# Kernel tuning notes

Hardware: AMD Instinct MI355X
Metric: run time of the kernel (lower is better)

The kernel has to match this reference:

```python
import jax, jax.numpy as jnp
from jax import lax

D_MODEL = 1024
BATCH = 4
SEQ = 4096
DEPTH = 1
DEC_BATCH = 16
DEC_SEQ = 32
PAST_LEN = 4096

CHUNK = 64
N_HEADS = 16
Q_LORA = 256
KV_LORA = 128
NOPE_DIM = 64
ROPE_DIM = 32
V_DIM = 64
QK_DIM = NOPE_DIM + ROPE_DIM
ROPE_THETA = 10000.0
Q_BLOCK = 128
LRU_WIDTH = D_MODEL
LRU_BLOCKS = 8
LRU_BLOCK_W = LRU_WIDTH // LRU_BLOCKS
LRU_CONV_W = 4
RG_C = 8.0
D_FF = 2816
FFN_CONV_W = 3
EPS = 1e-6
N_IN = Q_LORA + KV_LORA + ROPE_DIM + LRU_WIDTH + 2 * D_MODEL
IN_SPLITS = (Q_LORA,
             Q_LORA + KV_LORA,
             Q_LORA + KV_LORA + ROPE_DIM,
             Q_LORA + KV_LORA + ROPE_DIM + LRU_WIDTH,
             Q_LORA + KV_LORA + ROPE_DIM + LRU_WIDTH + D_MODEL)


def rms_norm(x, g):
    xf = x.astype(jnp.float32)
    y = xf * lax.rsqrt(jnp.mean(xf * xf, axis=-1, keepdims=True) + EPS)
    return (y * g.astype(jnp.float32)).astype(x.dtype)


def rope_tables(pos):
    inv = ROPE_THETA ** (-jnp.arange(0, ROPE_DIM, 2, dtype=jnp.float32) / ROPE_DIM)
    ang = pos.astype(jnp.float32)[:, None] * inv[None, :]
    return jnp.cos(ang), jnp.sin(ang)


def apply_rope(x, cos, sin):
    half = x.shape[-1] // 2
    x1, x2 = x[..., :half], x[..., half:]
    c = cos.astype(x.dtype)
    s = sin.astype(x.dtype)
    return jnp.concatenate([x1 * c - x2 * s, x1 * s + x2 * c], axis=-1)


def causal_dwconv(x, buf, w, b):
    width = w.shape[0]
    t = x.shape[1]
    xc = jnp.concatenate([buf.astype(x.dtype), x], axis=1)
    y = xc[:, 0:t] * w[0]
    for j in range(1, width):
        y = y + xc[:, j:j + t] * w[j]
    return y + b, xc[:, xc.shape[1] - (width - 1):]


def chunk_causal_mla(q_nope, q_rope, k_nope, k_rope, v, q_pos, k_pos):
    b, t, h, _ = q_nope.shape
    qb = t if t <= Q_BLOCK else Q_BLOCK
    nb = t // qb
    scale = QK_DIM ** -0.5
    k_chunk = k_pos // CHUNK

    def to_blocks(a):
        return jnp.moveaxis(a.reshape((b, nb, qb) + a.shape[2:]), 1, 0)

    def one_block(args):
        qn, qr, qp = args
        s = (jnp.einsum('bqhd,bkhd->bhqk', qn, k_nope, preferred_element_type=jnp.float32)
             + jnp.einsum('bqhr,bkr->bhqk', qr, k_rope, preferred_element_type=jnp.float32))
        visible = k_chunk[None, :] <= (qp // CHUNK)[:, None]
        s = jnp.where(visible[None, None], s * scale, -jnp.inf)
        p = jax.nn.softmax(s, axis=-1).astype(v.dtype)
        return jnp.einsum('bhqk,bkhd->bqhd', p, v)

    o = lax.map(one_block, (to_blocks(q_nope), to_blocks(q_rope), q_pos.reshape(nb, qb)))
    return jnp.moveaxis(o, 0, 1).reshape(b, t, h * v.shape[-1])


def rg_lru(u, h0, w_rg, b_rg, w_ig, b_ig, lam):
    b, t, c = u.shape
    ub = u.reshape(b, t, LRU_BLOCKS, LRU_BLOCK_W)
    r = jax.nn.sigmoid(jnp.einsum('btnc,ncd->btnd', ub, w_rg).reshape(b, t, c) + b_rg)
    i = jax.nn.sigmoid(jnp.einsum('btnc,ncd->btnd', ub, w_ig).reshape(b, t, c) + b_ig)
    log_a = (-RG_C * r.astype(jnp.float32)) * jax.nn.softplus(-lam.astype(jnp.float32))
    a = jnp.exp(log_a)
    mult = jnp.sqrt(-jnp.expm1(2.0 * log_a))
    bt = mult * (i * u).astype(jnp.float32)
    bt = bt.at[:, 0].add(a[:, 0] * h0.astype(jnp.float32))

    def combine(left, right):
        a_l, b_l = left
        a_r, b_r = right
        return a_l * a_r, a_r * b_l + b_r

    _, h = lax.associative_scan(combine, (a, bt), axis=1)
    return h.astype(u.dtype), h[:, -1].astype(h0.dtype)


def hybrid_layer(x, q_pos, past_lat, past_kr, h0, lru_buf, ffn_buf,
                 g_mix_norm, w_in, g_q_a, w_q_b, g_kv_a, w_kv_b, g_qn, g_qr, g_kn, g_kr,
                 lru_conv_w, lru_conv_b, w_rg, b_rg, w_ig, b_ig, lru_lambda,
                 w_out, g_ffn_norm, w_up, ffn_conv_w, ffn_conv_b, w_down):
    b, t, _ = x.shape
    xn = rms_norm(x, g_mix_norm)
    z = xn @ w_in
    c_q, c_kv, k_r, u, gate_a, gate_b = jnp.split(z, IN_SPLITS, axis=-1)
    cos, sin = rope_tables(q_pos)
    q = (rms_norm(c_q, g_q_a) @ w_q_b).reshape(b, t, N_HEADS, QK_DIM)
    q_nope = rms_norm(q[..., :NOPE_DIM], g_qn)
    q_rope = apply_rope(rms_norm(q[..., NOPE_DIM:], g_qr), cos[:, None, :], sin[:, None, :])
    c_kv = rms_norm(c_kv, g_kv_a)
    k_r = apply_rope(rms_norm(k_r, g_kr), cos, sin)
    lat_all = jnp.concatenate([past_lat.astype(x.dtype), c_kv], axis=1)
    kr_all = jnp.concatenate([past_kr.astype(x.dtype), k_r], axis=1)
    n_k = lat_all.shape[1]
    kv = (lat_all @ w_kv_b).reshape(b, n_k, N_HEADS, NOPE_DIM + V_DIM)
    k_nope = rms_norm(kv[..., :NOPE_DIM], g_kn)
    v = kv[..., NOPE_DIM:]
    attn = chunk_causal_mla(q_nope, q_rope, k_nope, kr_all, v, q_pos,
                            jnp.arange(n_k, dtype=jnp.int32))
    u_c, lru_buf_new = causal_dwconv(u, lru_buf, lru_conv_w, lru_conv_b)
    rec, h_last = rg_lru(u_c, h0, w_rg, b_rg, w_ig, b_ig, lru_lambda)
    mixed = jax.nn.sigmoid(gate_a) * attn + jax.nn.sigmoid(gate_b) * rec
    x = x + mixed @ w_out
    up = rms_norm(x, g_ffn_norm) @ w_up
    up_c, ffn_buf_new = causal_dwconv(up, ffn_buf, ffn_conv_w, ffn_conv_b)
    gate, val = jnp.split(up_c, 2, axis=-1)
    x = x + (jax.nn.silu(gate) * val) @ w_down
    return x, (c_kv, k_r, h_last, lru_buf_new, ffn_buf_new)


def setup_inputs(seed: int = 0) -> dict:
    key = jax.random.key(seed)
    ks = jax.random.split(key, 40)
    f32 = jnp.float32

    def nrm(k, shape, scale):
        return jax.random.normal(k, shape, f32) * scale

    def gain(k, shape):
        return 1.0 + 0.01 * jax.random.normal(k, shape, f32)

    a0 = jax.random.uniform(ks[29], (DEPTH, LRU_WIDTH), f32, minval=0.9, maxval=0.999)
    return {
        'x_prompt': nrm(ks[0], (BATCH, SEQ, D_MODEL), 1.0),
        'x_sample': nrm(ks[1], (DEC_BATCH, DEC_SEQ, D_MODEL), 1.0),
        'cache_kv_latent': nrm(ks[2], (DEPTH, DEC_BATCH, PAST_LEN, KV_LORA), 1.0),
        'cache_k_rope': nrm(ks[3], (DEPTH, DEC_BATCH, PAST_LEN, ROPE_DIM), 1.0),
        'state_lru_h': nrm(ks[4], (DEPTH, DEC_BATCH, LRU_WIDTH), 0.5),
        'state_lru_conv': nrm(ks[5], (DEPTH, DEC_BATCH, LRU_CONV_W - 1, LRU_WIDTH), 1.0),
        'state_ffn_conv': nrm(ks[6], (DEPTH, DEC_BATCH, FFN_CONV_W - 1, 2 * D_FF), 1.0),
        'g_mix_norm': gain(ks[7], (DEPTH, D_MODEL)),
        'w_in': nrm(ks[8], (DEPTH, D_MODEL, N_IN), D_MODEL ** -0.5),
        'g_q_a': gain(ks[9], (DEPTH, Q_LORA)),
        'w_q_b': nrm(ks[10], (DEPTH, Q_LORA, N_HEADS * QK_DIM), Q_LORA ** -0.5),
        'g_kv_a': gain(ks[11], (DEPTH, KV_LORA)),
        'w_kv_b': nrm(ks[12], (DEPTH, KV_LORA, N_HEADS * (NOPE_DIM + V_DIM)), KV_LORA ** -0.5),
        'g_qn': gain(ks[13], (DEPTH, NOPE_DIM)),
        'g_qr': gain(ks[14], (DEPTH, ROPE_DIM)),
        'g_kn': gain(ks[15], (DEPTH, NOPE_DIM)),
        'g_kr': gain(ks[16], (DEPTH, ROPE_DIM)),
        'lru_conv_w': nrm(ks[17], (DEPTH, LRU_CONV_W, LRU_WIDTH), LRU_CONV_W ** -0.5),
        'lru_conv_b': nrm(ks[18], (DEPTH, LRU_WIDTH), 0.01),
        'w_rg': nrm(ks[19], (DEPTH, LRU_BLOCKS, LRU_BLOCK_W, LRU_BLOCK_W), LRU_BLOCK_W ** -0.5),
        'b_rg': nrm(ks[20], (DEPTH, LRU_WIDTH), 0.01),
        'w_ig': nrm(ks[21], (DEPTH, LRU_BLOCKS, LRU_BLOCK_W, LRU_BLOCK_W), LRU_BLOCK_W ** -0.5),
        'b_ig': nrm(ks[22], (DEPTH, LRU_WIDTH), 0.01),
        'lru_lambda': jnp.log(a0) - jnp.log1p(-a0),
        'w_out': nrm(ks[23], (DEPTH, D_MODEL, D_MODEL), D_MODEL ** -0.5),
        'g_ffn_norm': gain(ks[24], (DEPTH, D_MODEL)),
        'w_up': nrm(ks[25], (DEPTH, D_MODEL, 2 * D_FF), D_MODEL ** -0.5),
        'ffn_conv_w': nrm(ks[26], (DEPTH, FFN_CONV_W, 2 * D_FF), FFN_CONV_W ** -0.5),
        'ffn_conv_b': nrm(ks[27], (DEPTH, 2 * D_FF), 0.01),
        'w_down': nrm(ks[28], (DEPTH, D_FF, D_MODEL), D_FF ** -0.5),
    }


def reference(x_prompt, x_sample, cache_kv_latent, cache_k_rope, state_lru_h, state_lru_conv,
              state_ffn_conv, g_mix_norm, w_in, g_q_a, w_q_b, g_kv_a, w_kv_b, g_qn, g_qr, g_kn, g_kr,
              lru_conv_w, lru_conv_b, w_rg, b_rg, w_ig, b_ig, lru_lambda, w_out, g_ffn_norm,
              w_up, ffn_conv_w, ffn_conv_b, w_down):
    bp, tp = x_prompt.shape[0], x_prompt.shape[1]
    ts = x_sample.shape[1]
    past = cache_kv_latent.shape[2]
    dt = x_prompt.dtype
    pos_p = jnp.arange(tp, dtype=jnp.int32)
    pos_s = past + jnp.arange(ts, dtype=jnp.int32)
    yp, ys = x_prompt, x_sample
    p_states = [[], [], [], [], []]
    s_states = [[], [], [], [], []]
    for l in range(DEPTH):
        lp = (g_mix_norm[l], w_in[l], g_q_a[l], w_q_b[l], g_kv_a[l], w_kv_b[l], g_qn[l], g_qr[l],
              g_kn[l], g_kr[l], lru_conv_w[l], lru_conv_b[l], w_rg[l], b_rg[l], w_ig[l], b_ig[l],
              lru_lambda[l], w_out[l], g_ffn_norm[l], w_up[l], ffn_conv_w[l], ffn_conv_b[l], w_down[l])
        yp, st_p = hybrid_layer(yp, pos_p,
                                jnp.zeros((bp, 0, KV_LORA), dt), jnp.zeros((bp, 0, ROPE_DIM), dt),
                                jnp.zeros((bp, LRU_WIDTH), dt),
                                jnp.zeros((bp, LRU_CONV_W - 1, LRU_WIDTH), dt),
                                jnp.zeros((bp, FFN_CONV_W - 1, 2 * D_FF), dt), *lp)
        ys, st_s = hybrid_layer(ys, pos_s, cache_kv_latent[l], cache_k_rope[l], state_lru_h[l],
                                state_lru_conv[l], state_ffn_conv[l], *lp)
        for j in range(5):
            p_states[j].append(st_p[j])
            s_states[j].append(st_s[j])
    p_lat, p_kr, p_h, p_conv, p_ffn = [jnp.stack(s, axis=0) for s in p_states]
    s_lat, s_kr, s_h, s_conv, s_ffn = [jnp.stack(s, axis=0) for s in s_states]
    return (yp, ys, p_lat, p_kr, p_h, p_conv, p_ffn, s_lat, s_kr, s_h, s_conv, s_ffn)
```

## Files before the change

kernel.hip:

```cpp
#include <hip/hip_runtime.h>
#include <cstdio>
#include <cstdint>

#ifndef MK_LAUNCHES
#define MK_LAUNCHES 1
#endif

#define LAS __attribute__((address_space(3)))
#define DI __device__ __forceinline__
typedef unsigned short bf16_t;
typedef short bf16x8 __attribute__((ext_vector_type(8)));
typedef short s16x4 __attribute__((ext_vector_type(4)));
typedef float f32x4 __attribute__((ext_vector_type(4)));
typedef float f32x2 __attribute__((ext_vector_type(2)));
typedef float f32x16 __attribute__((ext_vector_type(16)));
typedef unsigned u32x4 __attribute__((ext_vector_type(4)));
typedef unsigned u32x2 __attribute__((ext_vector_type(2)));
typedef __bf16 bf16x2_t __attribute__((ext_vector_type(2)));

constexpr int DM = 1024, PB = 4, PT = 4096, SB = 16, ST = 32, PAST = 4096;
constexpr int MP = PB * PT, MS = SB * ST, MT = MP + MS;
constexpr int NH = 16, QL = 256, KVL = 128, NOPE = 64, ROPE = 32, QKD = 96;
constexpr int DFF = 2816, NUP = 2 * DFF;
constexpr int SKEYS = PAST + ST;
// ... 737 lines not shown
    for (int i = gt; i < SKEYS * 16; i += NGT) { const int pos = i >> 4, k = i & 15;
        const float inv = exp2f(-(float)k * (13.287712379549449f / 16.0f));
        const double rev = (double)((float)pos * inv) * 0.15915494309189535;
        const float fr_ = (float)(rev - floor(rev));
        ((f32x2*)(ws + WS_TAB))[i] = (f32x2){__builtin_amdgcn_cosf(fr_), __builtin_amdgcn_sinf(fr_)}; }
}

template <int GR>
DI void conv_rows(Frame& F, const int m0, const int c, const bf16_t* u, const float* cw, const float* cb, const float* cst) {
    const int t0 = m0 < MP ? (m0 & (PT - 1)) : ((m0 - MP) & (ST - 1)); const int T = m0 < MP ? PT : ST;
    u32x4 ux[GR + 3];
#pragma unroll
    for (int i = 0; i < GR + 3; ++i) { const int row = (t0 == 0 && i < 3) ? m0 : m0 - 3 + i;
        ux[i] = *(const u32x4*)(u + (size_t)row * DM + c); }
    float x[GR + 3][8];
#pragma unroll
    for (int i = 0; i < GR + 3; ++i) { const u32x4 w = ux[i];
        x[i][0] = bflo(w.x); x[i][1] = bfhi(w.x); x[i][2] = bflo(w.y); x[i][3] = bfhi(w.y); x[i][4] = bflo(w.z); x[i][5] = bfhi(w.z); x[i][6] = bflo(w.w); x[i][7] = bfhi(w.w); }
    if (t0 == 0) {
#pragma unroll
        for (int i = 0; i < 3; ++i) {
            if (m0 >= MP) { const float* sp = cst + ((size_t)((m0 - MP) >> 5) * 3 + i) * DM + c; const f32x4 a = *(const f32x4*)sp, b = *(const f32x4*)(sp + 4);
                x[i][0] = a[0]; x[i][1] = a[1]; x[i][2] = a[2]; x[i][3] = a[3]; x[i][4] = b[0]; x[i][5] = b[1]; x[i][6] = b[2]; x[i][7] = b[3]; }
            else {
#pragma unroll
                for (int e = 0; e < 8; ++e) x[i][e] = 0.f; } } }
    f32x4 w0[4], w1[4];
#pragma unroll
    for (int j = 0; j < 4; ++j) { w0[j] = *(const f32x4*)(cw + j * DM + c); w1[j] = *(const f32x4*)(cw + j * DM + c + 4); }
    const f32x4 b0 = *(const f32x4*)(cb + c), b1 = *(const f32x4*)(cb + c + 4);
    bf16_t* ucp = (bf16_t*)(F.ws + WS_UC);
#pragma unroll
    for (int r = 0; r < GR; ++r) { const int m = m0 + r, t = t0 + r;
        float y[8];
#pragma unroll
        for (int e = 0; e < 4; ++e) { y[e] = b0[e]; y[4 + e] = b1[e]; }
#pragma unroll
        for (int j = 0; j < 4; ++j)
#pragma unroll
            for (int e = 0; e < 4; ++e) { y[e] += w0[j][e] * x[r + j][e]; y[4 + e] += w1[j][e] * x[r + j][4 + e]; }
        u32x4 w; w.x = cvtpk(y[0], y[1]); w.y = cvtpk(y[2], y[3]); w.z = cvtpk(y[4], y[5]); w.w = cvtpk(y[6], y[7]);
        *(u32x4*)(ucp + (size_t)m * DM + c) = w;
        if (t >= T - 3) { float* oc = m < MP ? F.out + O_PCONV + ((size_t)(m >> 12) * 3 + (t - (T - 3))) * DM : F.out + O_SCONV + ((size_t)((m - MP) >> 5) * 3 + (t - (T - 3))) * DM;
            *(f32x4*)(oc + c) = (f32x4){x[r + 3][0], x[r + 3][1], x[r + 3][2], x[r + 3][3]}; *(f32x4*)(oc + c + 4) = (f32x4){x[r + 3][4], x[r + 3][5], x[r + 3][6], x[r + 3][7]}; } }
}
DI void conv_own_units(Frame& F, const pg8::StaticOrder& S) {
    const int tid = F.wave * 64 + fresh_lane();
    const bf16_t* u = (const bf16_t*)(F.out + O_Y); const float* cw = F.in(17); const float* cb = F.in(18); const float* cst = F.in(5);
    pg8::Unit un;
    for (int i = 0; S.next(i, un); ++i) conv_rows<8>(F, un.pm * 256 + (tid >> 4) * 8, un.pn * 128 + (tid & 15) * 8, u, cw, cb, cst);
    asm volatile("s_waitcnt vmcnt(0)" ::: "memory"); __syncthreads();
}

DI void lru_small(Frame& F) {
    const int lane = fresh_lane(), wid = F.wave, l15 = lane & 15, kq = lane >> 4;
    const bf16_t* uc = (const bf16_t*)(F.ws + WS_UC); const bf16_t* wl = (const bf16_t*)(F.ws + WS_WLRU);
    bf16_t* la = (bf16_t*)(F.ws + WS_LA); bf16_t* bt = (bf16_t*)(F.ws + WS_BT);
    const float* b_rg = F.in(20); const float* b_ig = F.in(22); const float* sp8 = (const float*)(F.ws + WS_SP8);
    for (int task = F.bid; task < (MS / 16) * 8; task += F.G) {
        const int rbk = task >> 3, blk = task & 7;
        if (wid == 0) conv_rows<4>(F, MP + rbk * 16 + (lane >> 4) * 4, blk * 128 + (lane & 15) * 8, (const bf16_t*)(F.out + O_Y), F.in(17), F.in(18), F.in(5));
        asm volatile("s_waitcnt vmcnt(0)" ::: "memory"); __syncthreads();
        const bf16_t* ap = uc + (size_t)(MP + rbk * 16 + l15) * DM + blk * 128 + 8 * kq;
        const bf16_t* bp = wl + (size_t)(blk * 256 + 16 * wid + l15) * 128 + 8 * kq;
        bf16x8 a[4], br[4], bi[4];
#pragma unroll
        for (int s = 0; s < 4; ++s) { a[s] = *(const bf16x8*)(ap + 32 * s); br[s] = *(const bf16x8*)(bp + 32 * s); bi[s] = *(const bf16x8*)(bp + (size_t)128 * 128 + 32 * s); }
        f32x4 cr = (f32x4){0.f, 0.f, 0.f, 0.f}, ci = cr;
#pragma unroll
        for (int s = 0; s < 4; ++s) { cr = __builtin_amdgcn_mfma_f32_16x16x32_bf16(a[s], br[s], cr, 0, 0, 0); ci = __builtin_amdgcn_mfma_f32_16x16x32_bf16(a[s], bi[s], ci, 0, 0, 0); }
        const int ch = blk * 128 + ((16 * wid + l15) & ~31) + dperm((16 * wid + l15) & 31, 0);
        const float brg = b_rg[ch], big = b_ig[ch], sp = sp8[ch];
#pragma unroll
        for (int r = 0; r < 4; ++r) { const size_t row = (size_t)MP + rbk * 16 + 4 * kq + r;
            const float uv = bf2f(uc[row * DM + ch]);
            const float rg = sigmoidf_(cr[r] + brg), ig = sigmoidf_(ci[r] + big);
            const float loga = rg * sp, m2 = 1.0f - __builtin_amdgcn_exp2f(2.0f * loga * LOG2E);
            la[row * DM + ch] = (bf16_t)(cvtpk(loga * LOG2E, 0.f) & 0xffffu);
            bt[row * DM + ch] = (bf16_t)(cvtpk(sqrtf(m2) * ig * uv, 0.f) & 0xffffu); }
    }
}

DI void scan_local_own(Frame& F, const pg8::StaticOrder& S) {
    const bf16_t* la = (const bf16_t*)(F.ws + WS_LA); const bf16_t* bt = (const bf16_t*)(F.ws + WS_BT);
    float* Ap = (float*)(F.ws + WS_AGG); float* Bp = Ap + PB * 64 * DM;
    const int tid = F.wave * 64 + fresh_lane();
    asm volatile("s_waitcnt vmcnt(0)" ::: "memory"); __syncthreads();
    pg8::Unit u;
    for (int i = 0; S.next(i, u); i += 2) {
        pg8::Unit v = u; const int which = tid >> 8; bool have = true;
        if (which == 1) have = S.next(i + 1, v);
        if (have) { const int seg4 = (tid >> 6) & 3, cp = v.pn * 64 + (tid & 63);
            const int row0 = v.pm * 256 + seg4 * 64, b = row0 >> 12, seg = (row0 & (PT - 1)) >> 6; const size_t base = (size_t)row0 * DM + 2 * cp;
            float A0 = 1.f, A1 = 1.f, H0 = 0.f, H1 = 0.f;
#pragma unroll 8
            for (int t = 0; t < 64; ++t) { const unsigned lw = *(const unsigned*)(la + base + (size_t)t * DM), bw = *(const unsigned*)(bt + base + (size_t)t * DM);
                const float a0 = __builtin_amdgcn_exp2f(bflo(lw)), a1 = __builtin_amdgcn_exp2f(bfhi(lw)); H0 = a0 * H0 + bflo(bw); H1 = a1 * H1 + bfhi(bw); A0 *= a0; A1 *= a1; }
            *(f32x2*)(Ap + ((size_t)b * 64 + seg) * DM + 2 * cp) = (f32x2){A0, A1}; *(f32x2*)(Bp + ((size_t)b * 64 + seg) * DM + 2 * cp) = (f32x2){H0, H1}; }
    }
}
constexpr int SCAN_EXTRA0 = (MT / 256) * 6 - 256;
DI void p5_scan_apply(Frame& F) {
    const bf16_t* la = (const bf16_t*)(F.ws + WS_LA); const bf16_t* bt = (const bf16_t*)(F.ws + WS_BT); bf16_t* gates = (bf16_t*)(F.ws + WS_GATES);
    const float* Ap = (const float*)(F.ws + WS_AGG); const float* Bp = Ap + PB * 64 * DM;
    const int NP = PB * 64 * 512, NS = SB * 512;
    const int tid = F.wave * 64 + fresh_lane();
    for (int it = 0;; ++it) {
        int idx;
        if (F.G == 256) { if (it == 0) idx = (F.bid >> 6) * 32768 + (((F.bid & 63) + 8 * F.wave) & 63) * 512 + tid;
            else if (it == 1 && F.bid >= SCAN_EXTRA0 && F.bid < SCAN_EXTRA0 + NS / NTHREADS) idx = NP + (F.bid - SCAN_EXTRA0) * NTHREADS + tid; else break; }
        else { idx = F.bid * NTHREADS + tid + it * F.G * NTHREADS; if (idx >= NP + NS) break; }
        float H0, H1; size_t row0; int nsteps; float* oh = nullptr; int cp;
        if (idx < NP) { cp = idx & 511; const int seg = (idx >> 9) & 63, b = idx >> 15; H0 = 0.f; H1 = 0.f;
            for (int s0 = 0; s0 < seg; s0 += 8) {
                f32x2 a[8], h[8];
#pragma unroll
                for (int q = 0; q < 8; ++q) { const int si = s0 + q < 63 ? s0 + q : 63; a[q] = *(const f32x2*)(Ap + ((size_t)b * 64 + si) * DM + 2 * cp); h[q] = *(const f32x2*)(Bp + ((size_t)b * 64 + si) * DM + 2 * cp); }
#pragma unroll
                for (int q = 0; q < 8; ++q) if (s0 + q < seg) { H0 = a[q][0] * H0 + h[q][0]; H1 = a[q][1] * H1 + h[q][1]; } }
            row0 = (size_t)b * PT + seg * 64; nsteps = 64; if (seg == 63) oh = F.out + O_PH + (size_t)b * DM + 2 * cp; }
        else { const int j = idx - NP; cp = j & 511; const int b = j >> 9; const f32x2 h = *(const f32x2*)(F.in(4) + (size_t)b * DM + 2 * cp); H0 = h[0]; H1 = h[1];
            row0 = (size_t)MP + b * ST; nsteps = ST; oh = F.out + O_SH + (size_t)b * DM + 2 * cp; }
        for (int t0 = 0; t0 < nsteps; t0 += 8) {
            unsigned lw[8], bw[8], gv[8];
#pragma unroll
            for (int t = 0; t < 8; ++t) { const size_t r = row0 + t0 + t; lw[t] = *(const unsigned*)(la + r * DM + 2 * cp); bw[t] = *(const unsigned*)(bt + r * DM + 2 * cp); gv[t] = *(const unsigned*)(gates + r * 2048 + 1024 + 2 * cp); }
#pragma unroll
            for (int t = 0; t < 8; ++t) { H0 = __builtin_amdgcn_exp2f(bflo(lw[t])) * H0 + bflo(bw[t]); H1 = __builtin_amdgcn_exp2f(bfhi(lw[t])) * H1 + bfhi(bw[t]); gv[t] = cvtpk(bflo(gv[t]) * H0, bfhi(gv[t]) * H1); }
#pragma unroll
            for (int t = 0; t < 8; ++t) *(unsigned*)(gates + (row0 + t0 + t) * 2048 + 1024 + 2 * cp) = gv[t];
        }
        if (oh) *(f32x2*)oh = (f32x2){H0, H1};
    }
}

struct FinOut {
    const float* xs; bf16_t* xmb; float* ssrow;
    DI void operator()(int row, int cb, int col, f32x4 sum, int lane) const {
        col = (col & ~31) + dperm(col & 31, 0);
        const size_t m = (size_t)MP + row; const f32x4 v = *(const f32x4*)(xs + (size_t)row * DM + col) + sum;
        u32x2 w; w.x = cvtpk(v[0], v[1]); w.y = cvtpk(v[2], v[3]); *(u32x2*)(xmb + (m + 2) * DM + col) = w;
        float ss = (v[0] * v[0] + v[1] * v[1]) + (v[2] * v[2] + v[3] * v[3]);
        ss += __shfl_xor(ss, 1); ss += __shfl_xor(ss, 2); ss += __shfl_xor(ss, 4); ss += __shfl_xor(ss, 8);
        if ((lane & 15) == 0) (void)__hip_atomic_fetch_add(ssrow + m + 2, ss, __ATOMIC_RELAXED, __HIP_MEMORY_SCOPE_AGENT); }
};
struct FinDown {
    const bf16_t* xmb; float* y;
    DI void operator()(int row, int cb, int col, f32x4 sum, int lane) const { const size_t m = (size_t)MP + row; const u32x2 w = *(const u32x2*)(xmb + (m + 2) * DM + col);
        *(f32x4*)(y + m * DM + col) = (f32x4){bflo(w.x), bfhi(w.x), bflo(w.y), bfhi(w.y)} + sum; }
};
template <int STEPS, class Fin>
DI void small_gemm(Frame& F, const bf16_t* A, int lda, const bf16_t* Bt, int ldb, const Fin& fin) {
    LAS char* lds = (LAS char*)F.lds;
    const int lane = fresh_lane(), wid = F.wave, tid = wid * 64 + lane, r32 = lane & 31, hi = lane >> 5;
    constexpr int BATCH = (STEPS % 11 == 0) ? 11 : 8;
    static_assert(STEPS % BATCH == 0, "small_gemm batch");
    for (int u = F.bid; u < (MS / 32) * 16; u += F.G) {
        const int rb = u >> 4, cb = u & 15;
        const bf16_t* ap = A + (size_t)(rb * 32 + r32) * lda + wid * STEPS * 16 + 8 * hi;
        const bf16_t* bp0 = Bt + (size_t)(cb * 64 + r32) * ldb + wid * STEPS * 16 + 8 * hi;
        const bf16_t* bp1 = bp0 + (size_t)32 * ldb;
        f32x16 acc0, acc1;
#pragma unroll
        for (int r = 0; r < 16; ++r) { acc0[r] = 0.f; acc1[r] = 0.f; }
        for (int s0 = 0; s0 < STEPS; s0 += BATCH) {
            bf16x8 a[BATCH], b0[BATCH], b1[BATCH];
#pragma unroll
            for (int s = 0; s < BATCH; ++s) { a[s] = *(const bf16x8*)(ap + (s0 + s) * 16); b0[s] = *(const bf16x8*)(bp0 + (s0 + s) * 16); b1[s] = *(const bf16x8*)(bp1 + (s0 + s) * 16); }
#pragma unroll
            for (int s = 0; s < BATCH; ++s) { acc0 = MFMA32(a[s], b0[s], acc0); acc1 = MFMA32(a[s], b1[s], acc1); }
        }
        LAS float* ob = (LAS float*)lds + wid * 2048;
#pragma unroll
        for (int r = 0; r < 16; ++r) { const int row = crow(r, hi); ob[row * 64 + r32] = acc0[r]; ob[row * 64 + 32 + r32] = acc1[r]; }
        __syncthreads();
        { const int row = tid >> 4, c4 = (tid & 15) * 4; f32x4 sum = (f32x4){0.f, 0.f, 0.f, 0.f};
#pragma unroll
          for (int w = 0; w < 8; ++w) sum += *(const LAS f32x4*)((const LAS float*)lds + w * 2048 + row * 64 + c4);
          fin(rb * 32 + row, cb, cb * 64 + c4, sum, lane); }
        __syncthreads();
    }
}

DI s16x4 vtr(const LAS char* p) { return __builtin_bit_cast(s16x4, __builtin_amdgcn_ds_read_tr16_b64_v4i16((LAS s16x4*)p)); }
constexpr int KCH = 1024;

DI float attn_negb(Frame& F) {
    float mqn = 0.f, mqr = 0.f, mkn = 0.f, mkr = 0.f;
    for (int i = 0; i < 64; ++i) { mqn = fmaxf(mqn, fabsf(F.in(13)[i])); mkn = fmaxf(mkn, fabsf(F.in(15)[i])); }
    for (int i = 0; i < 32; ++i) { mqr = fmaxf(mqr, fabsf(F.in(14)[i])); mkr = fmaxf(mkr, fabsf(F.in(16)[i])); }
    const float bq = sqrtf(64.f * mqn * mqn + 32.f * mqr * mqr), bk = sqrtf(64.f * mkn * mkn + 32.f * mkr * mkr);
    return -(bq * bk * QSCALE * 1.001f);
}

DI void merge_store8(const bf16_t* gates, bf16_t* mix, size_t m, int col, const float* o) {
    const u32x4 ga = *(const u32x4*)(gates + m * 2048 + col), rr = *(const u32x4*)(gates + m * 2048 + 1024 + col);
    u32x4 w;
    w.x = cvtpk(bflo(ga.x) * o[0] + bflo(rr.x), bfhi(ga.x) * o[1] + bfhi(rr.x)); w.y = cvtpk(bflo(ga.y) * o[2] + bflo(rr.y), bfhi(ga.y) * o[3] + bfhi(rr.y));
    w.z = cvtpk(bflo(ga.z) * o[4] + bflo(rr.z), bfhi(ga.z) * o[5] + bfhi(rr.z)); w.w = cvtpk(bflo(ga.w) * o[6] + bflo(rr.w), bfhi(ga.w) * o[7] + bfhi(rr.w));
    *(u32x4*)(mix + m * DM + col) = w;
}

constexpr int A_SLOT = 12288 + 8192, A_NS = 4;
constexpr int A_WSF = A_NS * A_SLOT, A_OST = A_WSF + 2048, A_END = A_OST + 8 * 4096;
static_assert(A_END <= 131072, "attention LDS");
#define VMWAIT(n) asm volatile("s_waitcnt vmcnt(" #n ")" ::: "memory")
DI void attn_prompt_unit(Frame& F, int b, int h, int qb, float negb) {
    LAS char* lds = (LAS char*)F.lds;
    const int lane = fresh_lane(), wid = F.wave, r32 = lane & 31, hi = lane >> 5;
    const bf16_t* KN = (const bf16_t*)(F.out + O_Y); const bf16_t* V = KN + (size_t)MP * DM;
    const bf16_t* KR = (const bf16_t*)(F.ws + WS_KR);
    const size_t rowbase = (size_t)b * PT; const int q0 = qb * 256;
    const bf16_t* Q = q_part(F.ws, rowbase + q0);
    const int NT = (q0 + 256) / 64, cw = (q0 + 32 * wid) / 64;
    const bf16_t* kng = KN + (rowbase + lane) * DM + h * 64 + wid * 8;
    const bf16_t* krg = KR + (rowbase + lane) * ROPE + (wid & 3) * 8;
    const bf16_t* vg = V + (rowbase + 16 * (wid & 3) + (lane >> 2)) * DM + h * 64 + (wid >> 2) * 32 + (lane & 3) * 8;
#define A_DMA(t) do { const int sl_ = ((t) & 3) * A_SLOT; const size_t adv_ = (size_t)(t) * 64; \
        __builtin_amdgcn_global_load_lds((const unsigned*)(kng + adv_ * DM), (LAS unsigned*)(lds + sl_ + wid * KCH), 16, 0, 0); \
        if (wid < 4) __builtin_amdgcn_global_load_lds((const unsigned*)(krg + adv_ * ROPE), (LAS unsigned*)(lds + sl_ + (8 + wid) * KCH), 16, 0, 0); \
        __builtin_amdgcn_global_load_lds((const unsigned*)(vg + adv_ * DM), (LAS unsigned*)(lds + sl_ + 12288 + wid * 1024), 16, 0, 0); } while (0)
    A_DMA(0); if (NT > 1) A_DMA(1); if (NT > 2) A_DMA(2);
    bf16x8 qf[6];
    { const bf16_t* qp = Q + (rowbase + q0 + wid * 32 + r32) * 1536 + h * QKD + 8 * hi;
#pragma unroll
      for (int s = 0; s < 6; ++s) qf[s] = *(const bf16x8*)(qp + 16 * s); }
    f32x16 o0, o1, negm;
#pragma unroll
    for (int r = 0; r < 16; ++r) { o0[r] = 0.f; o1[r] = 0.f; negm[r] = negb; }
    float lsum = 0.f;
    const int vrd = ((lane >> 4) & 1) * 32 + (lane & 3) * 8 + (4 * hi + ((lane & 15) >> 2)) * 64;
    for (int t = 0; t < NT; ++t) {
        { const int rem = NT - 1 - t;
          if (rem >= 2) { if (wid < 4) VMWAIT(6); else VMWAIT(4); }
          else if (rem == 1) { if (wid < 4) VMWAIT(3); else VMWAIT(2); }
          else VMWAIT(0); }
        __builtin_amdgcn_s_barrier(); asm volatile("" ::: "memory");
        if (t + 3 < NT) A_DMA(t + 3);
        if (t <= cw) {
            const LAS char* kb = lds + (t & 3) * A_SLOT + r32 * 16;
            f32x16 p0 = negm, p1 = negm;
#pragma unroll
            for (int s = 0; s < 6; ++s) { const bf16x8 a0 = *(const LAS bf16x8*)(kb + (2 * s + hi) * KCH), a1 = *(const LAS bf16x8*)(kb + (2 * s + hi) * KCH + 512);
                p0 = MFMA32(a0, qf[s], p0); p1 = MFMA32(a1, qf[s], p1); }
            float sacc = 0.f;
#pragma unroll
            for (int r = 0; r < 16; ++r) { p0[r] = __builtin_amdgcn_exp2f(p0[r]); p1[r] = __builtin_amdgcn_exp2f(p1[r]); sacc += p0[r] + p1[r]; }
            lsum += sacc;
            u32x4 pw[4];
#pragma unroll
            for (int e = 0; e < 4; ++e) { pw[0][e] = cvtpk(p0[2 * e], p0[2 * e + 1]); pw[1][e] = cvtpk(p0[8 + 2 * e], p0[8 + 2 * e + 1]); pw[2][e] = cvtpk(p1[2 * e], p1[2 * e + 1]); pw[3][e] = cvtpk(p1[8 + 2 * e], p1[8 + 2 * e + 1]); }
            const LAS char* vb = lds + (t & 3) * A_SLOT + 12288 + vrd;
#pragma unroll
            for (int s2 = 0; s2 < 4; ++s2) {
                const s16x4 l0 = vtr(vb + s2 * 1024), h0 = vtr(vb + s2 * 1024 + 512), l1 = vtr(vb + 4096 + s2 * 1024), h1 = vtr(vb + 4096 + s2 * 1024 + 512);
                const bf16x8 vf0 = __builtin_shufflevector(l0, h0, 0, 1, 2, 3, 4, 5, 6, 7), vf1 = __builtin_shufflevector(l1, h1, 0, 1, 2, 3, 4, 5, 6, 7);
                const bf16x8 pa = __builtin_bit_cast(bf16x8, pw[s2]);
                o0 = MFMA32(pa, vf0, o0); o1 = MFMA32(pa, vf1, o1); }
        }
    }
#undef A_DMA
    lsum += __shfl_xor(lsum, 32);
    LAS float* wsf = (LAS float*)(lds + A_WSF) + wid * 64;
    if (hi == 0) wsf[r32] = lsum;
    LDS_WAIT();
    LAS bf16_t* stg = (LAS bf16_t*)(lds + A_OST) + wid * 2048;
#pragma unroll
    for (int r = 0; r < 16; ++r) { const int orow = crow(r, hi); const float rl = __builtin_amdgcn_rcpf(wsf[orow]);
        stg[orow * 64 + r32] = (bf16_t)(cvtpk(o0[r] * rl, 0.f) & 0xffffu); stg[orow * 64 + 32 + r32] = (bf16_t)(cvtpk(o1[r] * rl, 0.f) & 0xffffu); }
    LDS_WAIT();
    const bf16_t* gates = (const bf16_t*)(F.ws + WS_GATES); bf16_t* mix = (bf16_t*)(F.ws + WS_MIX);
#pragma unroll
    for (int i = 0; i < 4; ++i) { const int row = i * 8 + (lane >> 3), ch = lane & 7; const u32x4 v = *(const LAS u32x4*)(stg + row * 64 + ch * 8);
        const float o[8] = {bflo(v.x), bfhi(v.x), bflo(v.y), bfhi(v.y), bflo(v.z), bfhi(v.z), bflo(v.w), bfhi(v.w)};
        merge_store8(gates, mix, rowbase + q0 + wid * 32 + row, h * 64 + ch * 8, o); }
    __syncthreads();
}

DI void attn_prompt_unit64(Frame& F, int b, int h, int qb2) {
    LAS char* lds = (LAS char*)F.lds;
    const int lane = fresh_lane(), wid = F.wave, r32 = lane & 31, hi = lane >> 5;
    const bf16_t* KN = (const bf16_t*)(F.out + O_Y); const bf16_t* V = KN + (size_t)MP * DM;
    const bf16_t* KR = (const bf16_t*)(F.ws + WS_KR);
    const size_t rowbase = (size_t)b * PT; const int q0 = qb2 * 512;
    const bf16_t* Q = q_part(F.ws, rowbase + q0);
    const int NT = (q0 + 512) / 64, cw = q0 / 64 + wid;
    const bf16_t* kng = KN + (rowbase + lane) * DM + h * 64 + wid * 8;
    const bf16_t* krg = KR + (rowbase + lane) * ROPE + (wid & 3) * 8;
    const bf16_t* vg = V + (rowbase + 16 * (wid & 3) + (lane >> 2)) * DM + h * 64 + (wid >> 2) * 32 + (lane & 3) * 8;
#define A_DMA(t) do { const int sl_ = ((t) & 3) * A_SLOT; const size_t adv_ = (size_t)(t) * 64; \
        __builtin_amdgcn_global_load_lds((const unsigned*)(kng + adv_ * DM), (LAS unsigned*)(lds + sl_ + wid * KCH), 16, 0, 0); \
        if (wid < 4) __builtin_amdgcn_global_load_lds((const unsigned*)(krg + adv_ * ROPE), (LAS unsigned*)(lds + sl_ + (8 + wid) * KCH), 16, 0, 0); \
        __builtin_amdgcn_global_load_lds((const unsigned*)(vg + adv_ * DM), (LAS unsigned*)(lds + sl_ + 12288 + wid * 1024), 16, 0, 0); } while (0)
    A_DMA(0); A_DMA(1); A_DMA(2);
    bf16x8 qf[2][6];
#pragma unroll
    for (int hf = 0; hf < 2; ++hf) { const bf16_t* qp = Q + (rowbase + q0 + wid * 64 + hf * 32 + r32) * 1536 + h * QKD + 8 * hi;
#pragma unroll
        for (int s = 0; s < 6; ++s) qf[hf][s] = *(const bf16x8*)(qp + 16 * s); }
    const f32x16 zero16 = (f32x16){0.f, 0.f, 0.f, 0.f, 0.f, 0.f, 0.f, 0.f, 0.f, 0.f, 0.f, 0.f, 0.f, 0.f, 0.f, 0.f};
    f32x16 o[2][2];
#pragma unroll
    for (int hf = 0; hf < 2; ++hf) { o[hf][0] = zero16; o[hf][1] = zero16; }
    float lsum[2] = {0.f, 0.f};
    const int vrd = ((lane >> 4) & 1) * 32 + (lane & 3) * 8 + (4 * hi + ((lane & 15) >> 2)) * 64;
    for (int t = 0; t < NT; ++t) {
        { const int rem = NT - 1 - t;
          if (rem >= 2) { if (wid < 4) VMWAIT(6); else VMWAIT(4); }
          else if (rem == 1) { if (wid < 4) VMWAIT(3); else VMWAIT(2); }
          else VMWAIT(0); }
        __builtin_amdgcn_s_barrier(); asm volatile("" ::: "memory");
        if (t + 3 < NT) A_DMA(t + 3);
        if (t <= cw) {
            const LAS char* kb = lds + (t & 3) * A_SLOT + r32 * 16;
            f32x16 p[2][2];
#pragma unroll
            for (int s = 0; s < 6; ++s) { const bf16x8 a0 = *(const LAS bf16x8*)(kb + (2 * s + hi) * KCH), a1 = *(const LAS bf16x8*)(kb + (2 * s + hi) * KCH + 512);
#pragma unroll
                for (int hf = 0; hf < 2; ++hf) { p[hf][0] = MFMA32(a0, qf[hf][s], s == 0 ? zero16 : p[hf][0]); p[hf][1] = MFMA32(a1, qf[hf][s], s == 0 ? zero16 : p[hf][1]); } }
            u32x4 pw[2][4];
#pragma unroll
            for (int hf = 0; hf < 2; ++hf) { float sacc = 0.f;
#pragma unroll
                for (int r = 0; r < 16; ++r) { p[hf][0][r] = __builtin_amdgcn_exp2f(p[hf][0][r]); p[hf][1][r] = __builtin_amdgcn_exp2f(p[hf][1][r]); sacc += p[hf][0][r] + p[hf][1][r]; }
                lsum[hf] += sacc;
#pragma unroll
                for (int e = 0; e < 4; ++e) { pw[hf][0][e] = cvtpk(p[hf][0][2 * e], p[hf][0][2 * e + 1]); pw[hf][1][e] = cvtpk(p[hf][0][8 + 2 * e], p[hf][0][8 + 2 * e + 1]);
                    pw[hf][2][e] = cvtpk(p[hf][1][2 * e], p[hf][1][2 * e + 1]); pw[hf][3][e] = cvtpk(p[hf][1][8 + 2 * e], p[hf][1][8 + 2 * e + 1]); } }
            const LAS char* vb = lds + (t & 3) * A_SLOT + 12288 + vrd;
#pragma unroll
            for (int s2 = 0; s2 < 4; ++s2) {
                const s16x4 l0 = vtr(vb + s2 * 1024), h0 = vtr(vb + s2 * 1024 + 512), l1 = vtr(vb + 4096 + s2 * 1024), h1 = vtr(vb + 4096 + s2 * 1024 + 512);
                const bf16x8 vf0 = __builtin_shufflevector(l0, h0, 0, 1, 2, 3, 4, 5, 6, 7), vf1 = __builtin_shufflevector(l1, h1, 0, 1, 2, 3, 4, 5, 6, 7);
#pragma unroll
// ... 319 lines not shown
```

Measured before the change: 900.0 us.

## Stage small_gemm operands through LDS with double-buffered async global loads

Rewrites the decode-path small GEMM so each wave streams its A and B k-slices into a private double-buffered LDS region with global_load_lds. It waits on vmcnt so the loads for step k+2 overlap the MFMAs of step k. It also switches from 32x32x16 MFMAs with direct register loads to 16x16x32 MFMAs fed from LDS. The goal is to hide global memory latency and improve load coalescing, at the cost of more LDS traffic, an extra barrier per tile, and hand-managed waitcnt ordering.

```diff
diff --git a/kernel.hip b/kernel.hip
--- a/kernel.hip
+++ b/kernel.hip
@@ -913,27 +913,49 @@
 template <int STEPS, class Fin>
 DI void small_gemm(Frame& F, const bf16_t* A, int lda, const bf16_t* Bt, int ldb, const Fin& fin) {
     LAS char* lds = (LAS char*)F.lds;
-    const int lane = fresh_lane(), wid = F.wave, tid = wid * 64 + lane, r32 = lane & 31, hi = lane >> 5;
-    constexpr int BATCH = (STEPS % 11 == 0) ? 11 : 8;
-    static_assert(STEPS % BATCH == 0, "small_gemm batch");
+    const int lane = fresh_lane(), wid = F.wave, tid = wid * 64 + lane, l15 = lane & 15, kq = lane >> 4;
+    constexpr int NK = STEPS / 2;
+    static_assert(STEPS % 2 == 0, "small_gemm k-steps of 32");
+    LAS char* sb = lds + wid * 12288;
+    const unsigned frd = (unsigned)l15 * 64u + (unsigned)kq * 16u;
+#define SG_VMWAIT(n) asm volatile("s_waitcnt vmcnt(" #n ")" ::: "memory")
     for (int u = F.bid; u < (MS / 32) * 16; u += F.G) {
         const int rb = u >> 4, cb = u & 15;
-        const bf16_t* ap = A + (size_t)(rb * 32 + r32) * lda + wid * STEPS * 16 + 8 * hi;
-        const bf16_t* bp0 = Bt + (size_t)(cb * 64 + r32) * ldb + wid * STEPS * 16 + 8 * hi;
-        const bf16_t* bp1 = bp0 + (size_t)32 * ldb;
-        f32x16 acc0, acc1;
-#pragma unroll
-        for (int r = 0; r < 16; ++r) { acc0[r] = 0.f; acc1[r] = 0.f; }
-        for (int s0 = 0; s0 < STEPS; s0 += BATCH) {
-            bf16x8 a[BATCH], b0[BATCH], b1[BATCH];
-#pragma unroll
-            for (int s = 0; s < BATCH; ++s) { a[s] = *(const bf16x8*)(ap + (s0 + s) * 16); b0[s] = *(const bf16x8*)(bp0 + (s0 + s) * 16); b1[s] = *(const bf16x8*)(bp1 + (s0 + s) * 16); }
-#pragma unroll
-            for (int s = 0; s < BATCH; ++s) { acc0 = MFMA32(a[s], b0[s], acc0); acc1 = MFMA32(a[s], b1[s], acc1); }
+        const bf16_t* ga = A + (size_t)(rb * 32 + (lane >> 2)) * lda + wid * STEPS * 16 + 8 * (lane & 3);
+        const bf16_t* gb = Bt + (size_t)(cb * 64 + (lane >> 2)) * ldb + wid * STEPS * 16 + 8 * (lane & 3);
+#define SG_ISSUE(ks_, bf_) do { \
+        _Pragma("unroll") for (int j_ = 0; j_ < 2; ++j_) __builtin_amdgcn_global_load_lds((const unsigned*)(ga + (size_t)(16 * j_) * lda + (ks_) * 32), (LAS unsigned*)(sb + (bf_) * 6144 + j_ * 1024), 16, 0, 0); \
+        _Pragma("unroll") for (int j_ = 0; j_ < 4; ++j_) __builtin_amdgcn_global_load_lds((const unsigned*)(gb + (size_t)(16 * j_) * ldb + (ks_) * 32), (LAS unsigned*)(sb + (bf_) * 6144 + (2 + j_) * 1024), 16, 0, 0); } while (0)
+        f32x4 acc[2][4];
+#pragma unroll
+        for (int i = 0; i < 2; ++i)
+#pragma unroll
+            for (int j = 0; j < 4; ++j) acc[i][j] = (f32x4){0.f, 0.f, 0.f, 0.f};
+        SG_ISSUE(0, 0); if (NK > 1) SG_ISSUE(1, 1);
+#pragma unroll
+        for (int ks = 0; ks < NK; ++ks) {
+            if (ks + 1 < NK) SG_VMWAIT(6); else SG_VMWAIT(0);
+            bf16x8 a[2], b[4];
+#pragma unroll
+            for (int i = 0; i < 2; ++i) a[i] = *(const LAS bf16x8*)(sb + (ks & 1) * 6144 + i * 1024 + frd);
+#pragma unroll
+            for (int j = 0; j < 4; ++j) b[j] = *(const LAS bf16x8*)(sb + (ks & 1) * 6144 + (2 + j) * 1024 + frd);
+            asm volatile("s_waitcnt lgkmcnt(0)" ::: "memory");
+            if (ks + 2 < NK) SG_ISSUE(ks + 2, ks & 1);
+#pragma unroll
+            for (int i = 0; i < 2; ++i)
+#pragma unroll
+                for (int j = 0; j < 4; ++j) acc[i][j] = __builtin_amdgcn_mfma_f32_16x16x32_bf16(a[i], b[j], acc[i][j], 0, 0, 0);
         }
+#undef SG_ISSUE
+        __syncthreads();
         LAS float* ob = (LAS float*)lds + wid * 2048;
 #pragma unroll
-        for (int r = 0; r < 16; ++r) { const int row = crow(r, hi); ob[row * 64 + r32] = acc0[r]; ob[row * 64 + 32 + r32] = acc1[r]; }
+        for (int i = 0; i < 2; ++i)
+#pragma unroll
+            for (int j = 0; j < 4; ++j)
+#pragma unroll
+                for (int r = 0; r < 4; ++r) ob[(16 * i + 4 * kq + r) * 64 + 16 * j + l15] = acc[i][j][r];
         __syncthreads();
         { const int row = tid >> 4, c4 = (tid & 15) * 4; f32x4 sum = (f32x4){0.f, 0.f, 0.f, 0.f};
 #pragma unroll
@@ -941,6 +963,7 @@
           fin(rb * 32 + row, cb, cb * 64 + c4, sum, lane); }
         __syncthreads();
     }
+#undef SG_VMWAIT
 }
 
 DI s16x4 vtr(const LAS char* p) { return __builtin_bit_cast(s16x4, __builtin_amdgcn_ds_read_tr16_b64_v4i16((LAS s16x4*)p)); }
```

Result: no change. 888.4 us, median of 2 (-1.3%).
